# Kernel tuning notes

Hardware: AMD Instinct MI355X
Metric: run time of the kernel (lower is better)

Reference implementation:

```python
"""One inference step of a hybrid diffusion / flow-matching backbone (DEPTH layers).

Each layer: adaLN-modulated RMSNorm -> parallel head groups [grouped-query attention with
per-head q/k RMSNorm and 2-D axial rotary | multi-head latent attention with low-rank
compressed KV and decoupled 2-D rotary key], both fed by ONE combined input projection and
merged by ONE output projection -> gated residual -> adaLN-modulated RMSNorm -> SwiGLU FFN ->
gated residual. Final RMSNorm.

Context tokens form an un-noised prefix that uses the same weights, is modulated by c_ctx and
attends only to context keys (no position). Latent tokens (flattened grid, GRID_W columns)
attend in one softmax to all latent keys (2-D rotary) plus all cached context keys.

Inputs:
  x_prompt       (BATCH, SEQ, D_MODEL)            context tokens of new requests
  x_sample       (DEC_BATCH, DEC_SEQ, D_MODEL)    noisy latent tokens
  cache_k_a      (DEC_BATCH, DEPTH, PAST_LEN, N_KV_A, HEAD_DIM)  GQA context keys (normed, no rotary)
  cache_v_a      (DEC_BATCH, DEPTH, PAST_LEN, N_KV_A, HEAD_DIM)  GQA context values
  cache_ckv_b    (DEC_BATCH, DEPTH, PAST_LEN, KV_RANK)           MLA normed compressed KV latent
  cache_krope_b  (DEC_BATCH, DEPTH, PAST_LEN, ROPE_B)            MLA decoupled key (no rotary on context)
  c              (DEC_BATCH, D_MODEL)             conditioning vector of latent requests
  weights (stacked over DEPTH on the leading axis).
Outputs (tuple):
  y_prompt       (BATCH, SEQ, D_MODEL)
  y_sample       (DEC_BATCH, DEC_SEQ, D_MODEL)
  new_k_a        (BATCH, DEPTH, SEQ, N_KV_A, HEAD_DIM)
  new_v_a        (BATCH, DEPTH, SEQ, N_KV_A, HEAD_DIM)
  new_ckv_b      (BATCH, DEPTH, SEQ, KV_RANK)
  new_krope_b    (BATCH, DEPTH, SEQ, ROPE_B)
"""
import jax, jax.numpy as jnp
from jax import lax

D_MODEL = 2048
BATCH = 32
SEQ = 256
DEPTH = 4
DEC_BATCH = 4
DEC_SEQ = 2048
PAST_LEN = 256

GRID_W = 64
HEAD_DIM = 128
N_HEADS_A = 8
N_KV_A = 2
N_HEADS_B = 8
NOPE_B = 128
ROPE_B = 64
VDIM_B = 128
KV_RANK = 256
D_FF = ((8 * D_MODEL + 3 * 256 - 1) // (3 * 256)) * 256
Q_BLOCK = 128
ROPE_THETA = 10000.0
EPS = 1e-6

W_QA = N_HEADS_A * HEAD_DIM
W_KA = N_KV_A * HEAD_DIM
W_QB = N_HEADS_B * (NOPE_B + ROPE_B)
IN_COLS = W_QA + 2 * W_KA + W_QB + KV_RANK + ROPE_B
D_MIX = N_HEADS_A * HEAD_DIM + N_HEADS_B * VDIM_B


def rmsnorm(x, g):
    xf = x.astype(jnp.float32)
    y = xf * lax.rsqrt(jnp.mean(xf * xf, axis=-1, keepdims=True) + EPS)
    return (y * g.astype(jnp.float32)).astype(x.dtype)


def grid_angles(n_tokens, dim):
    n_rows = n_tokens // GRID_W
    row = jnp.repeat(jnp.arange(n_rows, dtype=jnp.float32), GRID_W)
    col = jnp.tile(jnp.arange(GRID_W, dtype=jnp.float32), n_rows)
    n_freq = dim // 4
    inv = ROPE_THETA ** (-jnp.arange(n_freq, dtype=jnp.float32) / n_freq)
    ang = jnp.concatenate([row[:, None] * inv, col[:, None] * inv], axis=-1)
    return jnp.cos(ang), jnp.sin(ang)


def apply_rope(x, cos, sin):
    xf = x.astype(jnp.float32)
    half = x.shape[-1] // 2
    x1, x2 = xf[..., :half], xf[..., half:]
    cs, sn = cos[None, :, None, :], sin[None, :, None, :]
    return jnp.concatenate([x1 * cs - x2 * sn, x2 * cs + x1 * sn], axis=-1).astype(x.dtype)


def attention(q, k, v):
    B, Lq, H, dq = q.shape
    Hk, dv = k.shape[2], v.shape[-1]
    G = H // Hk
    nb = Lq // Q_BLOCK
    qb = q.reshape(B, nb, Q_BLOCK, Hk, G, dq).transpose(1, 0, 2, 3, 4, 5)
    kf = k.astype(jnp.float32)
    vf = v.astype(jnp.float32)
    scale = dq ** -0.5

    def one_block(qblk):
        s = jnp.einsum('bqhgd,bkhd->bhgqk', qblk.astype(jnp.float32), kf) * scale
        p = jax.nn.softmax(s, axis=-1)
        return jnp.einsum('bhgqk,bkhe->bqhge', p, vf)

    out = lax.map(one_block, qb)
    return out.transpose(1, 0, 2, 3, 4, 5).reshape(B, Lq, H, dv).astype(q.dtype)


def project(h, w_in_l, qnorm_l, knorm_l, kvnorm_l):
    B, L, _ = h.shape
    p = jnp.einsum('bld,de->ble', h, w_in_l)
    o1 = W_QA
    o2 = o1 + W_KA
    o3 = o2 + W_KA
    o4 = o3 + W_QB
    o5 = o4 + KV_RANK
    q_a = rmsnorm(p[..., :o1].reshape(B, L, N_HEADS_A, HEAD_DIM), qnorm_l)
    k_a = rmsnorm(p[..., o1:o2].reshape(B, L, N_KV_A, HEAD_DIM), knorm_l)
    v_a = p[..., o2:o3].reshape(B, L, N_KV_A, HEAD_DIM)
    q_b = p[..., o3:o4].reshape(B, L, N_HEADS_B, NOPE_B + ROPE_B)
    ckv = rmsnorm(p[..., o4:o5], kvnorm_l)
    krope = p[..., o5:]
    return q_a, k_a, v_a, q_b, ckv, krope


def mla_expand(ckv, krope, w_uk_l, w_uv_l):
    B, L, _ = ckv.shape
    k_nope = jnp.einsum('blr,rn->bln', ckv, w_uk_l).reshape(B, L, N_HEADS_B, NOPE_B)
    v = jnp.einsum('blr,rn->bln', ckv, w_uv_l).reshape(B, L, N_HEADS_B, VDIM_B)
    k_r = jnp.broadcast_to(krope[:, :, None, :], (B, L, N_HEADS_B, ROPE_B))
    return jnp.concatenate([k_nope, k_r], axis=-1), v


def mix_out(o_a, o_b, w_o_l):
    B, L = o_a.shape[:2]
    o = jnp.concatenate([o_a.reshape(B, L, -1), o_b.reshape(B, L, -1)], axis=-1)
    return jnp.einsum('ble,ed->bld', o, w_o_l)


def swiglu(h, wg, wu, wd):
    a = jnp.einsum('bld,df->blf', h, wg)
    b = jnp.einsum('bld,df->blf', h, wu)
    return jnp.einsum('blf,fd->bld', jax.nn.silu(a) * b, wd)


def modulate(x, shift, scale):
    return x * (1 + scale) + shift


def setup_inputs(seed: int = 0) -> dict:
    key = jax.random.key(seed)
    ks = jax.random.split(key, 24)
    f32 = jnp.float32
    nrm = lambda k, shape, s: jax.random.normal(k, shape, f32) * s
    return {
        "x_prompt": nrm(ks[0], (BATCH, SEQ, D_MODEL), 1.0),
        "x_sample": nrm(ks[1], (DEC_BATCH, DEC_SEQ, D_MODEL), 1.0),
        "cache_k_a": nrm(ks[2], (DEC_BATCH, DEPTH, PAST_LEN, N_KV_A, HEAD_DIM), 1.0),
        "cache_v_a": nrm(ks[3], (DEC_BATCH, DEPTH, PAST_LEN, N_KV_A, HEAD_DIM), 1.0),
        "cache_ckv_b": nrm(ks[4], (DEC_BATCH, DEPTH, PAST_LEN, KV_RANK), 1.0),
        "cache_krope_b": nrm(ks[5], (DEC_BATCH, DEPTH, PAST_LEN, ROPE_B), 1.0),
        "c": nrm(ks[6], (DEC_BATCH, D_MODEL), 1.0),
        "c_ctx": nrm(ks[7], (D_MODEL,), 1.0),
        "w_ada": nrm(ks[8], (DEPTH, D_MODEL, 6 * D_MODEL), 0.5 * D_MODEL ** -0.5),
        "b_ada": nrm(ks[9], (DEPTH, 6 * D_MODEL), 0.02),
        "norm_attn": 1.0 + nrm(ks[10], (DEPTH, D_MODEL), 0.02),
        "norm_ffn": 1.0 + nrm(ks[11], (DEPTH, D_MODEL), 0.02),
        "w_in": nrm(ks[12], (DEPTH, D_MODEL, IN_COLS), D_MODEL ** -0.5),
        "qnorm_a": 1.0 + nrm(ks[13], (DEPTH, HEAD_DIM), 0.02),
        "knorm_a": 1.0 + nrm(ks[14], (DEPTH, HEAD_DIM), 0.02),
        "kvnorm_b": 1.0 + nrm(ks[15], (DEPTH, KV_RANK), 0.02),
        "w_uk_b": nrm(ks[16], (DEPTH, KV_RANK, N_HEADS_B * NOPE_B), KV_RANK ** -0.5),
        "w_uv_b": nrm(ks[17], (DEPTH, KV_RANK, N_HEADS_B * VDIM_B), KV_RANK ** -0.5),
        "w_o": nrm(ks[18], (DEPTH, D_MIX, D_MODEL), D_MIX ** -0.5),
        "w_gate": nrm(ks[19], (DEPTH, D_MODEL, D_FF), D_MODEL ** -0.5),
        "w_up": nrm(ks[20], (DEPTH, D_MODEL, D_FF), D_MODEL ** -0.5),
        "w_down": nrm(ks[21], (DEPTH, D_FF, D_MODEL), D_FF ** -0.5),
        "norm_final": 1.0 + nrm(ks[22], (D_MODEL,), 0.02),
    }


def reference(x_prompt, x_sample, cache_k_a, cache_v_a, cache_ckv_b, cache_krope_b, c,
              c_ctx, w_ada, b_ada, norm_attn, norm_ffn, w_in, qnorm_a, knorm_a, kvnorm_b,
              w_uk_b, w_uv_b, w_o, w_gate, w_up, w_down, norm_final):
    xp = x_prompt
    xs = x_sample
    cos_a, sin_a = grid_angles(xs.shape[1], HEAD_DIM)
    cos_b, sin_b = grid_angles(xs.shape[1], ROPE_B)
    silu_ctx = jax.nn.silu(c_ctx)
    silu_c = jax.nn.silu(c)
    ks_a, vs_a, ckvs_b, kropes_b = [], [], [], []

    for l in range(DEPTH):
        mc = jnp.einsum('d,de->e', silu_ctx, w_ada[l]) + b_ada[l]
        sh1, sc1, g1, sh2, sc2, g2 = jnp.split(mc, 6, axis=-1)
        h = modulate(rmsnorm(xp, norm_attn[l]), sh1, sc1)
        q_a, k_a, v_a, q_b, ckv, krope = project(h, w_in[l], qnorm_a[l], knorm_a[l], kvnorm_b[l])
        k_b, v_b = mla_expand(ckv, krope, w_uk_b[l], w_uv_b[l])
        o_a = attention(q_a, k_a, v_a)
        o_b = attention(q_b, k_b, v_b)
        xp = xp + g1 * mix_out(o_a, o_b, w_o[l])
        h = modulate(rmsnorm(xp, norm_ffn[l]), sh2, sc2)
        xp = xp + g2 * swiglu(h, w_gate[l], w_up[l], w_down[l])
        ks_a.append(k_a)
        vs_a.append(v_a)
        ckvs_b.append(ckv)
        kropes_b.append(krope)

        ms = (jnp.einsum('bd,de->be', silu_c, w_ada[l]) + b_ada[l])[:, None, :]
        sh1, sc1, g1, sh2, sc2, g2 = jnp.split(ms, 6, axis=-1)
        h = modulate(rmsnorm(xs, norm_attn[l]), sh1, sc1)
        q_a, k_a, v_a, q_b, ckv, krope = project(h, w_in[l], qnorm_a[l], knorm_a[l], kvnorm_b[l])
        q_a = apply_rope(q_a, cos_a, sin_a)
        k_a = apply_rope(k_a, cos_a, sin_a)
        q_b = jnp.concatenate([q_b[..., :NOPE_B], apply_rope(q_b[..., NOPE_B:], cos_b, sin_b)], axis=-1)
        krope = apply_rope(krope[:, :, None, :], cos_b, sin_b)[:, :, 0, :]
        k_a_all = jnp.concatenate([cache_k_a[:, l], k_a], axis=1)
        v_a_all = jnp.concatenate([cache_v_a[:, l], v_a], axis=1)
        ckv_all = jnp.concatenate([cache_ckv_b[:, l], ckv], axis=1)
        krope_all = jnp.concatenate([cache_krope_b[:, l], krope], axis=1)
        k_b, v_b = mla_expand(ckv_all, krope_all, w_uk_b[l], w_uv_b[l])
        o_a = attention(q_a, k_a_all, v_a_all)
        o_b = attention(q_b, k_b, v_b)
        xs = xs + g1 * mix_out(o_a, o_b, w_o[l])
        h = modulate(rmsnorm(xs, norm_ffn[l]), sh2, sc2)
        xs = xs + g2 * swiglu(h, w_gate[l], w_up[l], w_down[l])

    y_prompt = rmsnorm(xp, norm_final)
    y_sample = rmsnorm(xs, norm_final)
    new_k_a = jnp.stack(ks_a, axis=1)
    new_v_a = jnp.stack(vs_a, axis=1)
    new_ckv_b = jnp.stack(ckvs_b, axis=1)
    new_krope_b = jnp.stack(kropes_b, axis=1)
    return (y_prompt, y_sample, new_k_a, new_v_a, new_ckv_b, new_krope_b)
```

## Files before the change

### kernel.hip

```cpp
#include <hip/hip_runtime.h>
#include <cstdio>
#include <cstdint>


namespace pg8 {
#define PG8_LAS __attribute__((address_space(3)))
typedef unsigned short bf16_t;
typedef short bf16x8 __attribute__((ext_vector_type(8)));
typedef float f32x4 __attribute__((ext_vector_type(4)));
typedef unsigned u32x4 __attribute__((ext_vector_type(4)));
typedef int pg8_i32x4 __attribute__((ext_vector_type(4)));
constexpr int BM = 256, BK = 64, HALF = 128, HTB = HALF * BK * 2  , STAGE_BYTES = 8 * HTB, NXCD = 8, WGM = 8;

__host__ __device__ __forceinline__ int lds_byte(int r, int c) { const int st = (r >> 4) * 2 + (c >> 5), rr = r & 15, cc = c & 31, ob = rr * 64 + cc * 2; return st * 1024 + (ob ^ (((ob >> 9) & 1) << 5)); }
__host__ __device__ __forceinline__ void stage_rc(int b, int& R, int& C) { const int st = b / 1024, sb = b % 1024, swz = sb ^ (((sb >> 9) & 1) << 5); R = (st >> 1) * 16 + swz / 64; C = (st & 1) * 32 + (swz % 64) / 2; }
__host__ __device__ __forceinline__ int perm32(int rho) { const int n = rho >> 4, i = rho & 15; return 8 * (i >> 2) + 4 * n + (i & 3); }

struct Unit { int pm, pn; };
struct Gemm { const bf16_t* A; const bf16_t* Bt; int M, N, K; };

struct StaticOrder {
    int nM, nN, nwg, G, c;
    __host__ __device__ void init(int M, int N, int G_, int c_) { nM = M / BM; nN = N / BM; nwg = nM * nN; G = G_; c = c_; }
    __host__ __device__ bool next(int i, Unit& u) const {
// ... 100 lines not shown
                    int lo = __builtin_amdgcn_cvt_pk_fp8_f32(v0[0], v0[1], 0, false); lo = __builtin_amdgcn_cvt_pk_fp8_f32(v0[2], v0[3], lo, true);
                    int hi = __builtin_amdgcn_cvt_pk_fp8_f32(v1[0], v1[1], 0, false); hi = __builtin_amdgcn_cvt_pk_fp8_f32(v1[2], v1[3], hi, true);
                    *(u32x2*)(dst + ro + bj * HALF) = (u32x2){(unsigned)lo, (unsigned)hi}; } }
    }
};

struct InOrderB {
    int x, w;
    __device__ __forceinline__ bool next(int i, Unit& u) const {
        if (i >= 1) return false;
        if (w < 24) { u.pm = 8 * x + (w & 7); const int g = w >> 3; u.pn = g == 0 ? 4 : (g == 1 ? 12 : 13); return true; }
        u.pm = 8 * x + (w - 24); u.pn = 11; return true;
    }
    __device__ __forceinline__ void a_ready(const Unit&) const {}
    __device__ __forceinline__ void done(const Unit&) const {}
};
struct InOrderQ {
    int x, w;
    __device__ __forceinline__ bool next(int i, Unit& u) const {
        int f;
        if (w < 24) { if (i >= 3) return false; f = w + 24 * i; } else { if (i >= 1) return false; f = 72 + (w - 24); }
        u.pm = 8 * x + (f & 7); const int qt = f >> 3; u.pn = qt < 4 ? qt : qt + 1; return true;
    }
    __device__ __forceinline__ void a_ready(const Unit&) const {}
    __device__ __forceinline__ void done(const Unit&) const {}
};
struct UkvOrder {
    int x, p, cached;
    __device__ __forceinline__ bool next(int i, Unit& u) const {
        if (cached) { if (i >= 1) return false; u.pm = 32 + (x - 4) * 9; u.pn = p; return true; }
        const int pm = 8 * x + p;
        if (i < 8) { u.pm = pm < 32 ? pm : 32 + ((pm - 32) >> 3) * 9 + 1 + ((pm - 32) & 7); u.pn = i; return true; }
        return false;
    }
    __device__ __forceinline__ void a_ready(const Unit&) const {}
    __device__ __forceinline__ void done(const Unit&) const {}
};


template <class Epi, class Sched, bool ALIGN_EPI = false, bool SP2 = false, bool FP8 = false, int SCL_W = 0x7F7F7F7F, int SCL_A = 0x7F7F7F7F>
__device__ __forceinline__ void gemm_phase(PG8_LAS unsigned char* lds, const Gemm g, const Sched& S, const Epi& E) {
    int tid = threadIdx.x; asm volatile("" : "+v"(tid));
    const int wid = __builtin_amdgcn_readfirstlane(tid >> 6), lane = tid & 63, wr = wid >> 2, wc = wid & 3, fr = lane & 15, fq = lane >> 4;
    const int K = g.K, nt = FP8 ? K / (2 * BK) : K / BK;
    int sclw_ = SCL_W, scla_ = SCL_A; asm volatile("" : "+v"(sclw_), "+v"(scla_));
    unsigned voffA[2], voffB[2];
// ... 188 lines not shown
  if constexpr (MLA) { const int cb = hi * 32;
    const i32x8 a0 = LD32(Krs, KSWZ4(r32, cb), KSWZ4(r32, cb + 16)), a1 = LD32(Krs, KSWZ4(32 + r32, cb), KSWZ4(32 + r32, cb + 16));
    p0 = __builtin_amdgcn_mfma_scale_f32_32x32x64_f8f6f4(a0, q8[2], p0, 0, 0, 0, scl, 0, scl);
    p1 = __builtin_amdgcn_mfma_scale_f32_32x32x64_f8f6f4(a1, q8[2], p1, 0, 0, 0, scl, 0, scl); }
#undef LD32
}
template <int OFF> __device__ __forceinline__ i32x2 tr_read8(int vb) {
  i32x2 r; asm volatile("ds_read_b64_tr_b8 %0, %1 offset:%2" : "=&v"(r) : "v"(vb), "i"(OFF) : "memory"); return r;
}
__device__ __forceinline__ int v8_rd_base(int lane, int d0) { const int i16 = lane & 15, q = i16 >> 1, p = i16 & 1, g = (lane >> 4) & 1, hi = lane >> 5;
  return (32 * hi + q) * 128 + ((d0 ^ ((q >> 1) & 3)) << 5) + 16 * g + 8 * p; }
template <int BUF_OFF> __device__ __forceinline__ void pv_one(f32x16& od, int vb, const i32x8& pa, int scl) {
  const i32x2 t0 = tr_read8<BUF_OFF>(vb), t1 = tr_read8<BUF_OFF + 1024>(vb), t2 = tr_read8<BUF_OFF + 2048>(vb), t3 = tr_read8<BUF_OFF + 3072>(vb);
  asm volatile("s_waitcnt lgkmcnt(0)" ::: "memory"); SBAR();
  const i32x8 b = (i32x8){t0[0], t0[1], t1[0], t1[1], t2[0], t2[1], t3[0], t3[1]};
  od = __builtin_amdgcn_mfma_scale_f32_32x32x64_f8f6f4(pa, b, od, 0, 0, 0, scl, 0, scl);
}
template <int BUF_OFF> __device__ __forceinline__ void pv_d0(f32x16* o, const int (&vb)[4], const i32x8& pa, int scl) {
  pv_one<BUF_OFF>(o[0], vb[0], pa, scl); pv_one<BUF_OFF>(o[1], vb[1], pa, scl); pv_one<BUF_OFF>(o[2], vb[2], pa, scl); pv_one<BUF_OFF>(o[3], vb[3], pa, scl);
}

template <bool MLA, int LDK, int SDEPTH>
__device__ __forceinline__ void attn_unit(const unsigned char* __restrict__ Qn, const unsigned char* __restrict__ Qr, const unsigned char* __restrict__ Kn, const unsigned char* __restrict__ Kr,
                                          const unsigned char* __restrict__ Vh, bf16_t* __restrict__ Ob, int seq, ALAS char* lds) {
  constexpr int NQ = MLA ? 3 : 2, LDQN = 1024, LDQR = 512, LDO = 2048;
  constexpr float SCALE = MLA ? 0.07216878364870323f : 0.08838834764831845f;
  constexpr float C = SCALE * 1.4426950408889634f, THRS = THR / SCALE;
  int tid = threadIdx.x; asm volatile("" : "+v"(tid));
  const int wid = tid >> 6, lane = tid & 63, r32 = lane & 31, hi = lane >> 5;
  int scl = 0x7F7F7F7F; asm volatile("" : "+v"(scl));
  ALAS char* V_lds = lds; ALAS char* K_lds = lds + NBUF * SHM_V; ALAS char* KR_lds = lds + NBUF * SHM_V + NBUF * SHM_K + 2048;
  ALAS float* wsf = (ALAS float*)(lds + NBUF * SHM_V + NBUF * SHM_K) + wid * 64; ALAS float* li_l = wsf; ALAS float* al_l = wsf + 32;
  float m_reg = -1e30f, l_reg = 0; f32x16 o[4] = {}; i32x8 qr[NQ];
  { const unsigned char* Qw = Qn + (long)(wid * QBLK + r32) * LDQN + hi * 32;
#pragma unroll
    for (int ks = 0; ks < 2; ++ks) { const i32x4 l_ = *reinterpret_cast<const i32x4*>(Qw + ks * 64), h_ = *reinterpret_cast<const i32x4*>(Qw + ks * 64 + 16);
      qr[ks] = (i32x8){l_[0], l_[1], l_[2], l_[3], h_[0], h_[1], h_[2], h_[3]}; }
    if constexpr (MLA) { const unsigned char* Qw2 = Qr + (long)(wid * QBLK + r32) * LDQR + hi * 32;
      const i32x4 l_ = *reinterpret_cast<const i32x4*>(Qw2), h_ = *reinterpret_cast<const i32x4*>(Qw2 + 16);
      qr[2] = (i32x8){l_[0], l_[1], l_[2], l_[3], h_[0], h_[1], h_[2], h_[3]}; } }
  const int kr8 = tid >> 3, kc8 = (tid & 7) * 16;
  const int rr4 = (tid >> 2) & 63, rc4 = (tid & 3) * 16; const bool rope_thr = tid < 256;
  const int vl = (int)(uintptr_t)V_lds; const int vb0[4] = {vl + v8_rd_base(lane, 0), vl + v8_rd_base(lane, 1), vl + v8_rd_base(lane, 2), vl + v8_rd_base(lane, 3)};
  struct { i32x4 vs, ks, kr; } sr_[SDEPTH];
#define SLOAD(i, k0) do { sr_[i].vs = *reinterpret_cast<const i32x4*>(&Vh[(long)((k0) + kr8) * LDK + kc8]); sr_[i].ks = *reinterpret_cast<const i32x4*>(&Kn[(long)((k0) + kr8) * LDK + kc8]); \
    if constexpr (MLA) { if (rope_thr) sr_[i].kr = *reinterpret_cast<const i32x4*>(&Kr[(long)((k0) + rr4) * 64 + rc4]); } } while (0)
#define SWRITE(b, i) do { *(ALAS i32x4*)(V_lds + (b) * SHM_V + VSWZ8(kr8, (tid & 7))) = sr_[i].vs; *(ALAS i32x4*)(K_lds + (b) * SHM_K + KSWZ8(kr8, kc8)) = sr_[i].ks; \
// ... 17 lines not shown
      pv_d0<0>(o, vbx, pa, scl); partialSM(pB0, pB1, m_reg, mnB, alB, C, THRS);
      SWAIT(); SWRITE(wbi, SE);
      RESC(alB); __syncthreads(); kb = wbi; }
    { const int vbi = kb == 0 ? 2 : kb - 1, wbi = kb == 2 ? 0 : kb + 1; VBX(vbi);
      SBAR(); qkt<MLA>(pA0, pA1, K_lds + kb * SHM_K, KR_lds + kb * SHM_KR, qr, r32, hi, scl);
      finishSM(pB0, pB1, alB, l_reg, pa); SBAR();
      if (SDEPTH == 1 || j + 3 < NT) SLOAD(SE, (j + 1 + SDEPTH) * KVBLK); SBAR();
      pv_d0<0>(o, vbx, pa, scl); partialSM(pA0, pA1, m_reg, mnA, alA, C, THRS);
      SWAIT(); SWRITE(wbi, SO);
      RESC(alA); __syncthreads(); kb = wbi; }
  }
  { const int vbi = kb == 0 ? 2 : kb - 1; VBX(vbi);
    SBAR(); qkt<MLA>(pB0, pB1, K_lds + kb * SHM_K, KR_lds + kb * SHM_KR, qr, r32, hi, scl);
    finishSM(pA0, pA1, alA, l_reg, pa); SBAR();
    pv_d0<0>(o, vbx, pa, scl); partialSM(pB0, pB1, m_reg, mnB, alB, C, THRS); }
  __syncthreads(); RESC(alB);
  finishSM(pB0, pB1, alB, l_reg, pa); SBAR();
  { VBX(kb); pv_d0<0>(o, vbx, pa, scl); }
#undef VBX
  if (hi == 0) li_l[r32] = l_reg; asm volatile("s_waitcnt lgkmcnt(0)" ::: "memory");
  float rli[16];
#pragma unroll
  for (int r = 0; r < 16; ++r) rli[r] = __builtin_amdgcn_rcpf(li_l[crow(r, hi)]);
  bf16_t* Ow = Ob + (long)(wid * QBLK) * LDO;
#pragma unroll
  for (int r = 0; r < 16; r += 2) {
#pragma unroll
    for (int d0 = 0; d0 < 4; ++d0) {
      const float a = o[d0][r] * rli[r], b = o[d0][r + 1] * rli[r + 1];
      const float send = (lane & 1) ? a : b;
      const float recv = __uint_as_float((unsigned)__builtin_amdgcn_mov_dpp((int)__float_as_uint(send), 0xB1, 0xF, 0xF, true));
      const unsigned w = (lane & 1) ? cvtpk(recv, b) : cvtpk(a, recv);
      const int orow = crow(r + (lane & 1), hi);
      *reinterpret_cast<unsigned*>(Ow + (long)orow * LDO + d0 * 32 + (r32 & ~1)) = w;
    }
  }
  __syncthreads();
#undef SLOAD
#undef SWRITE
#undef SWAIT
#undef RESC
}
}


constexpr int NWAVES = 8;
constexpr int DM = 2048, NCTX = 8192, NLAT = 8192, MTOK = NCTX + NLAT, DEPTH = 4, NGRP = 5;
constexpr int IN_COLS = 3392, INP = 3584, DFF = 5632, NGU = 2 * DFF, KROWS = NCTX + 4 * 2304, MODW = 6 * DM;
constexpr int KCH = 32;
constexpr size_t OUT_Y = 0, OUT_KA = 33554432, OUT_VA = 41943040, OUT_CKV = 50331648, OUT_KR = 58720256, OUT_TOTAL = 60817408;
constexpr size_t MiB = 1u << 20;
constexpr size_t WS_CTL = 0, CTL_ZERO_BYTES = 1 * MiB;
constexpr size_t WS_MOD = 1 * MiB;
constexpr size_t WS_PART = 2 * MiB;
constexpr size_t WS_WIN = 32 * MiB, SZ_WIN = 14 * MiB;
constexpr size_t WS_WO = 88 * MiB, SZ_WO = 8 * MiB;
constexpr size_t WS_WGU = 120 * MiB, SZ_WGU = 44 * MiB;
constexpr size_t WS_WD = 296 * MiB, SZ_WD = 22 * MiB;
constexpr size_t WS_WUKV = 384 * MiB, SZ_WUKV = 1 * MiB;
constexpr size_t WS_X = 388 * MiB;
constexpr size_t WS_XN = 516 * MiB;
constexpr size_t WS_H = 580 * MiB;
constexpr size_t WS_QA = 756 * MiB, WS_QBN = 788 * MiB, WS_QBR = 820 * MiB, WS_O = 836 * MiB;
constexpr size_t WS_KA = 900 * MiB, SZ_KA = 9 * MiB, WS_VA = 936 * MiB, WS_CKV = 972 * MiB;
constexpr size_t WS_KR = 1008 * MiB, SZ_KR = 3 * MiB;
constexpr size_t WS_KBN = 1020 * MiB, WS_VB = 1054 * MiB;
constexpr size_t WS_WIN8 = 1088 * MiB, SZ_WIN8 = 7 * MiB;
constexpr size_t WS_XN8 = 1116 * MiB, WS_END = 1148 * MiB;
static_assert((size_t)KROWS * 256 * 2 <= SZ_KA && (size_t)KROWS * 64 * 2 <= SZ_KR && (size_t)KROWS * 1024 * 2 <= WS_VB - WS_KBN && (size_t)KCH * 4 * 5 * 12288 * 4 <= WS_WIN - WS_PART, "ws map");
constexpr int CW_BAR = 4096;
constexpr int RING_OFF = 0, RING_BYTES = 131072;
constexpr int XS_OFF = RING_BYTES;
constexpr int MISC_OFF = XS_OFF + 8192;
constexpr int PT_OFF = MISC_OFF + 256;
constexpr int LDS_BYTES = 147456;
static_assert(MISC_OFF + 128 <= LDS_BYTES && att::ATT_LDS_BYTES <= RING_BYTES, "LDS map");

#define GAS __attribute__((address_space(1)))
#define LAS __attribute__((address_space(3)))
typedef unsigned short bf16;
typedef unsigned v4u __attribute__((ext_vector_type(4)));
typedef unsigned v2u __attribute__((ext_vector_type(2)));
typedef float f32x4 __attribute__((ext_vector_type(4)));
#define LDS_WAIT() asm volatile("s_waitcnt lgkmcnt(0)" ::: "memory")
__device__ __forceinline__ unsigned pk2(float lo, float hi) { return pg8::cvt_pk_bf16(lo, hi); }
__device__ __forceinline__ float shx(float v, int lane, int m) { return __int_as_float(__builtin_amdgcn_ds_bpermute((lane ^ m) << 2, __float_as_int(v))); }
__device__ __forceinline__ float wave_sum(float v, int lane) {
#pragma unroll
    for (int o = 1; o < 64; o <<= 1) v += shx(v, lane, o);
    return v;
}
// ... 271 lines not shown
        v4u o; o.x = pk2(s[0 * 65], s[1 * 65]); o.y = pk2(s[2 * 65], s[3 * 65]); o.z = pk2(s[4 * 65], s[5 * 65]); o.w = pk2(s[6 * 65], s[7 * 65]);
        *(GAS v4u*)(WT + (size_t)dest_row<KIND>(n0 + n, row_off) * K + k0 + 8 * c) = o; }
    LDS_WAIT(); asm volatile("" ::: "memory");
}

__device__ __forceinline__ void p0_prologue(const Frame F) {
    const int tid = opaque_tid(), lane = tid & 63;
    const int gw = F.vcu * NWAVES + F.wave, NGW = F.G * NWAVES;
    const int gt = F.vcu * (NWAVES * 64) + tid, NGT = F.G * NWAVES * 64;
    LAS float* sl = (LAS float*)(F.lds);
    for (int i = tid; i < NGRP * DM; i += NWAVES * 64) { const int g = i / DM, k = i % DM; const float v = (g == 0) ? pin(F, I_CCTX)[k] : pin(F, I_C)[(g - 1) * DM + k]; sl[i] = silu_f(v); }
    __syncthreads();
    {
        float* part = (float*)(F.ws + WS_PART);
        for (int task = gw; task < DEPTH * 48 * KCH; task += NGW) {
            const int kc = task % KCH, cg = (task / KCH) % 48, l = task / (KCH * 48);
            const float* wp = pin(F, I_WADA) + ((size_t)l * DM + (size_t)kc * 64) * MODW + cg * 256 + lane * 4;
            f32x4 acc[NGRP];
#pragma unroll
            for (int g = 0; g < NGRP; ++g) acc[g] = (f32x4){0.f, 0.f, 0.f, 0.f};
            for (int k16 = 0; k16 < 64; k16 += 16) {
                f32x4 w[16];
#pragma unroll
                for (int q = 0; q < 16; ++q) w[q] = __builtin_nontemporal_load((const GAS f32x4*)(wp + (size_t)(k16 + q) * MODW));
#pragma unroll
                for (int q4 = 0; q4 < 16; q4 += 4)
#pragma unroll
                    for (int g = 0; g < NGRP; ++g) { const f32x4 s = *(const LAS f32x4*)(sl + g * DM + kc * 64 + k16 + q4);
                        acc[g] += w[q4 + 0] * s[0]; acc[g] += w[q4 + 1] * s[1]; acc[g] += w[q4 + 2] * s[2]; acc[g] += w[q4 + 3] * s[3]; }
            }
#pragma unroll
            for (int g = 0; g < NGRP; ++g) *(f32x4*)(part + (((size_t)kc * DEPTH + l) * NGRP + g) * MODW + cg * 256 + lane * 4) = acc[g];
        }
    }
    {
        __syncthreads();
        LAS float* scr = (LAS float*)(F.lds + F.wave * 16640);
        constexpr int I_IN = (DM / 64) * (IN_COLS / 64), I_O = (DM / 64) * (DM / 64), I_G = (DM / 64) * (DFF / 64), I_D = (DFF / 64) * (DM / 64), I_UK = (256 / 64) * (1024 / 64);
        constexpr int PER_L = I_IN + I_O + 2 * I_G + I_D + 2 * I_UK;
        struct TrDesc { const float* W; bf16* WT; unsigned char* W8; int K, N, kind, row_off, k0, n0; };
        auto decode = [&](int it) -> TrDesc {
            TrDesc t; const int l = it / PER_L; int r = it % PER_L;
            t.W8 = (unsigned char*)(F.ws + WS_WIN8 + (size_t)l * SZ_WIN8);
            if (r < I_IN) { t.W = pin(F, I_WIN) + (size_t)l * DM * IN_COLS; t.WT = (bf16*)(F.ws + WS_WIN + (size_t)l * SZ_WIN); t.K = DM; t.N = IN_COLS; t.kind = 1; t.row_off = 0; }
            else if ((r -= I_IN) < I_O) { t.W = pin(F, I_WO) + (size_t)l * DM * DM; t.WT = (bf16*)(F.ws + WS_WO + (size_t)l * SZ_WO); t.K = DM; t.N = DM; t.kind = 0; t.row_off = 0; }
            else if ((r -= I_O) < I_G) { t.W = pin(F, I_WG) + (size_t)l * DM * DFF; t.WT = (bf16*)(F.ws + WS_WGU + (size_t)l * SZ_WGU); t.K = DM; t.N = DFF; t.kind = 2; t.row_off = 0; }
            else if ((r -= I_G) < I_G) { t.W = pin(F, I_WU) + (size_t)l * DM * DFF; t.WT = (bf16*)(F.ws + WS_WGU + (size_t)l * SZ_WGU); t.K = DM; t.N = DFF; t.kind = 3; t.row_off = 0; }
            else if ((r -= I_G) < I_D) { t.W = pin(F, I_WD) + (size_t)l * DFF * DM; t.WT = (bf16*)(F.ws + WS_WD + (size_t)l * SZ_WD); t.K = DFF; t.N = DM; t.kind = 0; t.row_off = 0; }
            else if ((r -= I_D) < I_UK) { t.W = pin(F, I_WUK) + (size_t)l * 256 * 1024; t.WT = (bf16*)(F.ws + WS_WUKV + (size_t)l * SZ_WUKV); t.K = 256; t.N = 1024; t.kind = 0; t.row_off = 0; }
            else { r -= I_UK; t.W = pin(F, I_WUV) + (size_t)l * 256 * 1024; t.WT = (bf16*)(F.ws + WS_WUKV + (size_t)l * SZ_WUKV); t.K = 256; t.N = 1024; t.kind = 0; t.row_off = 1024; }
            const int nblk = t.N >> 6; t.k0 = 64 * (r / nblk); t.n0 = 64 * (r % nblk); return t;
        };
        const int lr = lane >> 4, lc = (lane & 15) * 4, c8 = lane & 7;
#define TR_LOAD(T, V) do { _Pragma("unroll") for (int i_ = 0; i_ < 16; ++i_) V[i_] = __builtin_nontemporal_load((const GAS f32x4*)((T).W + (size_t)((T).k0 + 4 * i_ + lr) * (T).N + (T).n0 + lc)); } while (0)
#define TR_FINISH(T, V) do { \
        _Pragma("unroll") for (int i_ = 0; i_ < 16; ++i_) { LAS float* d_ = scr + (4 * i_ + lr) * 65 + lc; d_[0] = V[i_][0]; d_[1] = V[i_][1]; d_[2] = V[i_][2]; d_[3] = V[i_][3]; } \
        LDS_WAIT(); asm volatile("" ::: "memory"); \
        _Pragma("unroll") for (int j_ = 0; j_ < 8; ++j_) { const int n_ = (T).n0 + (lane >> 3) + 8 * j_; const LAS float* s_ = scr + (8 * c8) * 65 + (lane >> 3) + 8 * j_; \
            const int dr_ = (T).kind == 1 ? win_dest(n_) : (T).kind == 2 ? ((n_ >> 7) << 8) + (n_ & 127) : (T).kind == 3 ? ((n_ >> 7) << 8) + 128 + (n_ & 127) : n_ + (T).row_off; \
            *(GAS v4u*)((T).WT + (size_t)dr_ * (T).K + (T).k0 + 8 * c8) = (v4u){pk2(s_[0 * 65], s_[1 * 65]), pk2(s_[2 * 65], s_[3 * 65]), pk2(s_[4 * 65], s_[5 * 65]), pk2(s_[6 * 65], s_[7 * 65])}; \
            if ((T).kind == 1) *(GAS v2u*)((GAS unsigned char*)(T).W8 + (size_t)dr_ * (T).K + (T).k0 + 8 * c8) = pg8::pk8_fp8(32.f * s_[0 * 65], 32.f * s_[1 * 65], 32.f * s_[2 * 65], 32.f * s_[3 * 65], 32.f * s_[4 * 65], 32.f * s_[5 * 65], 32.f * s_[6 * 65], 32.f * s_[7 * 65]);     } \
        LDS_WAIT(); asm volatile("" ::: "memory"); } while (0)
        {
            constexpr int NIT = DEPTH * PER_L;
            f32x4 va[16], vb[16]; TrDesc ta, tb; int it = gw;
            if (it < NIT) { ta = decode(it); TR_LOAD(ta, va); }
            while (it < NIT) {
                const int it1 = it + NGW, it2 = it + 2 * NGW;
                if (it1 < NIT) { tb = decode(it1); TR_LOAD(tb, vb); }
                TR_FINISH(ta, va);
                if (it1 >= NIT) break;
                if (it2 < NIT) { ta = decode(it2); TR_LOAD(ta, va); }
                TR_FINISH(tb, vb);
                it = it2;
            }
        }
#undef TR_LOAD
#undef TR_FINISH
        for (int i = gt; i < DEPTH * 49152; i += NGT) { const int l = i / 49152, q = i % 49152;
            *(GAS v4u*)((bf16*)(F.ws + WS_WIN + (size_t)l * SZ_WIN) + (size_t)IN_COLS * DM + (size_t)q * 8) = (v4u){0u, 0u, 0u, 0u}; }
    }
    for (int i = gt; i < DEPTH * 4 * 256 * 104; i += NGT) {
        const int q = i % 104, row = i / 104, j = row & 255, b = (row >> 8) & 3, l = row >> 10;
        const size_t krow = (size_t)NCTX + (size_t)b * 2304 + j, src_row = ((size_t)b * DEPTH + l) * 256 + j;
// ... 56 lines not shown
                if (MODE == 0 && l == 0) {
#pragma unroll
                    for (int j = 0; j < 4; ++j) *(v4u*)(X + (size_t)r * DM + 8 * lane + 512 * j) = (v4u){pk2(v[q][2 * j][0], v[q][2 * j][1]), pk2(v[q][2 * j][2], v[q][2 * j][3]), pk2(v[q][2 * j + 1][0], v[q][2 * j + 1][1]), pk2(v[q][2 * j + 1][2], v[q][2 * j + 1][3])};
                }
#pragma unroll
                for (int j = 0; j < 8; ++j) ss += (v[q][j][0] * v[q][j][0] + v[q][j][1] * v[q][j][1]) + (v[q][j][2] * v[q][j][2] + v[q][j][3] * v[q][j][3]);
                const float rstd = 1.0f / sqrtf(wave_sum(ss, lane) * (1.0f / DM) + 1e-6f);
                if (MODE == 2) {
#pragma unroll
                    for (int j = 0; j < 8; ++j) *(f32x4*)((float*)pin(F, 23) + OUT_Y + (size_t)r * DM + 8 * lane + 512 * (j >> 1) + 4 * (j & 1)) = v[q][j] * rstd * a[j];
                } else {
#pragma unroll
                    for (int j = 0; j < 4; ++j) { const f32x4 y0 = v[q][2 * j] * rstd * a[2 * j] + s[2 * j], y1 = v[q][2 * j + 1] * rstd * a[2 * j + 1] + s[2 * j + 1];
                        *(v4u*)(XN + (size_t)r * DM + 8 * lane + 512 * j) = (v4u){pk2(y0[0], y0[1]), pk2(y0[2], y0[3]), pk2(y1[0], y1[1]), pk2(y1[2], y1[3])};
                        if (MODE == 0) *(GAS v2u*)((GAS unsigned char*)(F.ws + WS_XN8) + (size_t)r * DM + 8 * lane + 512 * j) = pg8::pk8_fp8(y0[0], y0[1], y0[2], y0[3], y1[0], y1[1], y1[2], y1[3]); }
                } }
        }
    }
}
__device__ __forceinline__ void attn_phase(const Frame F, int l) {
    const unsigned char* Qa = (const unsigned char*)(F.ws + WS_QA); const unsigned char* Qbn = (const unsigned char*)(F.ws + WS_QBN); const unsigned char* Qbr = (const unsigned char*)(F.ws + WS_QBR);
    const unsigned char* Ka = (const unsigned char*)(F.ws + WS_KA + (size_t)l * SZ_KA); const unsigned char* Kr = (const unsigned char*)(F.ws + WS_KR + (size_t)l * SZ_KR); const unsigned char* Kbn = (const unsigned char*)(F.ws + WS_KBN);
    const unsigned char* Va = (const unsigned char*)(F.ws + WS_VA + (size_t)l * SZ_KA); const unsigned char* Vb = (const unsigned char*)(F.ws + WS_VB);
    bf16* O = (bf16*)(F.ws + WS_O);
    LAS char* lds = (LAS char*)(F.lds + RING_OFF);
    for (int pass = 0; pass < 2; ++pass)
        for (int u = F.vcu; u < 256; u += F.G) {
            const int h = pass == 0 ? ((u >> 3) & 7) : (u & 7);
            const size_t r0 = pass == 0 ? (size_t)NCTX + (size_t)(u >> 6) * 2048 + (size_t)(u & 7) * 256 : (size_t)(u >> 3) * 256;
            const size_t k0 = pass == 0 ? (size_t)NCTX + (size_t)(u >> 6) * 2304 : r0;
            const int seq = pass == 0 ? 2304 : 256;
            att::attn_unit<true, 1024, 2>(Qbn + r0 * 1024 + h * 128, Qbr + r0 * 512 + h * 64, Kbn + k0 * 1024 + h * 128, Kr + k0 * 64, Vb + k0 * 1024 + h * 128, O + r0 * 2048 + 1024 + h * 128, seq, lds);
        }
    for (int pass = 0; pass < 2; ++pass)
        for (int u = F.vcu; u < 256; u += F.G) {
            const int h = pass == 0 ? ((u >> 3) & 7) : (u & 7);
            const size_t r0 = pass == 0 ? (size_t)NCTX + (size_t)(u >> 6) * 2048 + (size_t)(u & 7) * 256 : (size_t)(u >> 3) * 256;
            const size_t k0 = pass == 0 ? (size_t)NCTX + (size_t)(u >> 6) * 2304 : r0;
            const int seq = pass == 0 ? 2304 : 256;
            att::attn_unit<false, 256, 2>(Qa + r0 * 1024 + h * 128, nullptr, Ka + k0 * 256 + (h >> 2) * 128, nullptr, Va + k0 * 256 + (h >> 2) * 128, O + r0 * 2048 + h * 128, seq, lds);
        }
}

enum { PH_PRO = 0, PH_MOD = 1, PH_L0 = 2, PH_PER_L = 8, PH_FINAL = PH_L0 + PH_PER_L * DEPTH, N_PH = PH_FINAL + 1 };
__global__ void __launch_bounds__(NWAVES * 64, 2) mk_fwd(Args args) {
    extern __shared__ __attribute__((aligned(16))) unsigned char lds[];
    Frame F;
    F.lds = (LAS unsigned char*)lds;
    volatile LAS unsigned* MISC = (volatile LAS unsigned*)(F.lds + MISC_OFF);
    F.wave = __builtin_amdgcn_readfirstlane((int)threadIdx.x >> 6);
    F.G = gridDim.x; { const int bx = blockIdx.x; F.vcu = (F.G % 8 == 0) ? (bx % 8) * (F.G / 8) + bx / 8 : bx; }
    F.ws = (GAS unsigned char*)args.ws;
    for (int u = threadIdx.x; u < (LDS_BYTES - MISC_OFF) / 4; u += NWAVES * 64) ((LAS unsigned*)(F.lds + MISC_OFF))[u] = 0u;
    __syncthreads();
    const int lo = args.ph_lo, hi = args.ph_hi;
    unsigned* barw = (unsigned*)(args.ws + WS_CTL) + CW_BAR;
    XcdBarrier bar; bar.bar = barw; bar.x = 0; bar.st = nullptr;
    if (hi - lo > 1) bar = xcd_barrier_post(barw, MISC + 8);
#define IN(k) (lo <= (k) && (k) < hi)
#define SEAM(k) do { if (IN(k) && IN((k) + 1)) { XcdBarrier b_ = bar; GAS unsigned* bw_ = (GAS unsigned*)b_.bar; volatile LAS unsigned* st_ = b_.st; \
    asm volatile("" : "+s"(bw_), "+s"(b_.x), "+s"(st_)); b_.bar = (unsigned*)bw_; b_.st = st_; xcd_barrier(b_); } } while (0)

    if (IN(PH_PRO)) p0_prologue(fresh(F));
// ... 30 lines not shown
                    pg8::gemm_phase<pg8::EpiUkv, pg8::UkvOrder, true, true>(P.lds + RING_OFF, g, S, E);
                }
            } else {
                { pg8::Gemm g{(const bf16*)(P.ws + WS_XN), (const bf16*)(P.ws + WS_WIN + (size_t)l * SZ_WIN), MTOK, INP, DM}; pg8::StaticOrder S; S.init(MTOK, INP, P.G, (int)blockIdx.x);
                  pg8::EpiIn E; E.lds = P.lds; E.ws = P.ws; E.l = l; E.pn_base = 0;
                  pg8::gemm_phase<pg8::EpiIn, pg8::StaticOrder, true, true>(P.lds + RING_OFF, g, S, E); }
            }
        }
        SEAM(pb + 1);
        if (IN(pb + 2)) {
            const Frame P = fresh(F);
            if (P.G != 256) {
                int kukv = 256; asm volatile("" : "+s"(kukv));
                pg8::Gemm g{(const bf16*)(P.ws + WS_CKV + (size_t)l * SZ_KA), (const bf16*)(P.ws + WS_WUKV + (size_t)l * SZ_WUKV), KROWS, 2048, kukv}; pg8::StaticOrder S; S.init(KROWS, 2048, P.G, (int)blockIdx.x);
                pg8::EpiUkv E{(unsigned char*)(P.ws + WS_KBN), (unsigned char*)(P.ws + WS_VB)};
                pg8::gemm_phase<pg8::EpiUkv, pg8::StaticOrder, true, true>(P.lds + RING_OFF, g, S, E);
            }
        }
        if (F.G != 256) SEAM(pb + 2);
        if (IN(pb + 3)) attn_phase(fresh(F), l);
        SEAM(pb + 3);
        if (IN(pb + 4)) {
            const Frame P = fresh(F);
            pg8::Gemm g{(const bf16*)(P.ws + WS_O), (const bf16*)(P.ws + WS_WO + (size_t)l * SZ_WO), MTOK, DM, DM}; pg8::StaticOrder S; S.init(MTOK, DM, P.G, (int)blockIdx.x);
            pg8::EpiRes E{(bf16*)(P.ws + WS_X), (const float*)(P.ws + WS_MOD) + (size_t)l * NGRP * MODW + 2 * DM};
            pg8::gemm_phase<pg8::EpiRes, pg8::StaticOrder, true, true>(P.lds + RING_OFF, g, S, E);
        }
        SEAM(pb + 4);
        if (IN(pb + 5)) norm_phase<1>(fresh(F), l);
        SEAM(pb + 5);
        if (IN(pb + 6)) {
            const Frame P = fresh(F);
            pg8::Gemm g{(const bf16*)(P.ws + WS_XN), (const bf16*)(P.ws + WS_WGU + (size_t)l * SZ_WGU), MTOK, NGU, DM}; pg8::StaticOrder S; S.init(MTOK, NGU, P.G, (int)blockIdx.x);
            pg8::EpiSwiglu E{(bf16*)(P.ws + WS_H)};
            { const int g_ = ((int)blockIdx.x >> 3) & 3; if (g_ == 1) __builtin_amdgcn_s_sleep(16); else if (g_ == 2) __builtin_amdgcn_s_sleep(32); else if (g_ == 3) __builtin_amdgcn_s_sleep(48); }
            pg8::gemm_phase<pg8::EpiSwiglu, pg8::StaticOrder, true, true>(P.lds + RING_OFF, g, S, E);
        }
        SEAM(pb + 6);
        if (IN(pb + 7)) {
            const Frame P = fresh(F);
            pg8::Gemm g{(const bf16*)(P.ws + WS_H), (const bf16*)(P.ws + WS_WD + (size_t)l * SZ_WD), MTOK, DM, DFF}; pg8::StaticOrder S; S.init(MTOK, DM, P.G, (int)blockIdx.x);
            pg8::EpiRes E{(bf16*)(P.ws + WS_X), (const float*)(P.ws + WS_MOD) + (size_t)l * NGRP * MODW + 5 * DM};
            pg8::gemm_phase<pg8::EpiRes, pg8::StaticOrder, true, true>(P.lds + RING_OFF, g, S, E);
        }
        SEAM(pb + 7);
    }
    if (IN(PH_FINAL)) norm_phase<2>(fresh(F), 0);
#undef IN
#undef SEAM
// ... 31 lines not shown
```

Before: 6.097 ms.

## Run latent-token output projection in FP8 with attention writing FP8 outputs

Attention for the latent pass now writes its outputs as scaled FP8 into a spare workspace buffer when the grid has 256 blocks. The output-projection weights also get an FP8 transposed copy during weight prep. The output projection is then split: the latent half of the rows uses an FP8 GEMM and the context half stays bf16, each scheduled with a new fixed half-order. Weight-transpose loads also drop their nontemporal hints. The goal is to halve operand bandwidth and raise MFMA throughput for the largest O-projection, at the cost of lower precision on those activations.

```diff
diff --git a/kernel.hip b/kernel.hip
--- a/kernel.hip
+++ b/kernel.hip
@@ -146,6 +146,12 @@
         if (w < 24) { if (i >= 3) return false; f = w + 24 * i; } else { if (i >= 1) return false; f = 72 + (w - 24); }
         u.pm = 8 * x + (f & 7); const int qt = f >> 3; u.pn = qt < 4 ? qt : qt + 1; return true;
     }
+    __device__ __forceinline__ void a_ready(const Unit&) const {}
+    __device__ __forceinline__ void done(const Unit&) const {}
+};
+struct HalfOrder {
+    int x, w, half;
+    __device__ __forceinline__ bool next(int i, Unit& u) const { if (i >= 1) return false; u.pm = 32 * half + 4 * x + (w & 3); u.pn = w >> 2; return true; }
     __device__ __forceinline__ void a_ready(const Unit&) const {}
     __device__ __forceinline__ void done(const Unit&) const {}
 };
@@ -380,7 +386,7 @@
 
 template <bool MLA, int LDK, int SDEPTH>
 __device__ __forceinline__ void attn_unit(const unsigned char* __restrict__ Qn, const unsigned char* __restrict__ Qr, const unsigned char* __restrict__ Kn, const unsigned char* __restrict__ Kr,
-                                          const unsigned char* __restrict__ Vh, bf16_t* __restrict__ Ob, int seq, ALAS char* lds) {
+                                          const unsigned char* __restrict__ Vh, bf16_t* __restrict__ Ob, unsigned char* __restrict__ Ob8, bool o8, int seq, ALAS char* lds) {
   constexpr int NQ = MLA ? 3 : 2, LDQN = 1024, LDQR = 512, LDO = 2048;
   constexpr float SCALE = MLA ? 0.07216878364870323f : 0.08838834764831845f;
   constexpr float C = SCALE * 1.4426950408889634f, THRS = THR / SCALE;
@@ -444,7 +450,7 @@
   float rli[16];
 #pragma unroll
   for (int r = 0; r < 16; ++r) rli[r] = __builtin_amdgcn_rcpf(li_l[crow(r, hi)]);
-  bf16_t* Ow = Ob + (long)(wid * QBLK) * LDO;
+  bf16_t* Ow = Ob + (long)(wid * QBLK) * LDO; unsigned char* Ow8 = Ob8 + (long)(wid * QBLK) * LDO;
 #pragma unroll
   for (int r = 0; r < 16; r += 2) {
 #pragma unroll
@@ -452,9 +458,10 @@
       const float a = o[d0][r] * rli[r], b = o[d0][r + 1] * rli[r + 1];
       const float send = (lane & 1) ? a : b;
       const float recv = __uint_as_float((unsigned)__builtin_amdgcn_mov_dpp((int)__float_as_uint(send), 0xB1, 0xF, 0xF, true));
-      const unsigned w = (lane & 1) ? cvtpk(recv, b) : cvtpk(a, recv);
+      const float lo_ = (lane & 1) ? recv : a, hi_ = (lane & 1) ? b : recv;
       const int orow = crow(r + (lane & 1), hi);
-      *reinterpret_cast<unsigned*>(Ow + (long)orow * LDO + d0 * 32 + (r32 & ~1)) = w;
+      if (o8) *reinterpret_cast<unsigned short*>(Ow8 + (long)orow * LDO + d0 * 32 + (r32 & ~1)) = (unsigned short)__builtin_amdgcn_cvt_pk_fp8_f32(16.0f * lo_, 16.0f * hi_, 0, false);
+      else *reinterpret_cast<unsigned*>(Ow + (long)orow * LDO + d0 * 32 + (r32 & ~1)) = cvtpk(lo_, hi_);
     }
   }
   __syncthreads();
@@ -488,7 +495,8 @@
 constexpr size_t WS_KR = 1008 * MiB, SZ_KR = 3 * MiB;
 constexpr size_t WS_KBN = 1020 * MiB, WS_VB = 1054 * MiB;
 constexpr size_t WS_WIN8 = 1088 * MiB, SZ_WIN8 = 7 * MiB;
-constexpr size_t WS_XN8 = 1116 * MiB, WS_END = 1148 * MiB;
+constexpr size_t WS_WO8 = 1148 * MiB, SZ_WO8 = 4 * MiB;
+constexpr size_t WS_XN8 = 1116 * MiB, WS_END = 1164 * MiB;
 static_assert((size_t)KROWS * 256 * 2 <= SZ_KA && (size_t)KROWS * 64 * 2 <= SZ_KR && (size_t)KROWS * 1024 * 2 <= WS_VB - WS_KBN && (size_t)KCH * 4 * 5 * 12288 * 4 <= WS_WIN - WS_PART, "ws map");
 constexpr int CW_BAR = 4096;
 constexpr int RING_OFF = 0, RING_BYTES = 131072;
@@ -806,7 +814,7 @@
             for (int k16 = 0; k16 < 64; k16 += 16) {
                 f32x4 w[16];
 #pragma unroll
-                for (int q = 0; q < 16; ++q) w[q] = __builtin_nontemporal_load((const GAS f32x4*)(wp + (size_t)(k16 + q) * MODW));
+                for (int q = 0; q < 16; ++q) w[q] = *(const GAS f32x4*)(wp + (size_t)(k16 + q) * MODW);
 #pragma unroll
                 for (int q4 = 0; q4 < 16; q4 += 4)
 #pragma unroll
@@ -827,7 +835,7 @@
             TrDesc t; const int l = it / PER_L; int r = it % PER_L;
             t.W8 = (unsigned char*)(F.ws + WS_WIN8 + (size_t)l * SZ_WIN8);
             if (r < I_IN) { t.W = pin(F, I_WIN) + (size_t)l * DM * IN_COLS; t.WT = (bf16*)(F.ws + WS_WIN + (size_t)l * SZ_WIN); t.K = DM; t.N = IN_COLS; t.kind = 1; t.row_off = 0; }
-            else if ((r -= I_IN) < I_O) { t.W = pin(F, I_WO) + (size_t)l * DM * DM; t.WT = (bf16*)(F.ws + WS_WO + (size_t)l * SZ_WO); t.K = DM; t.N = DM; t.kind = 0; t.row_off = 0; }
+            else if ((r -= I_IN) < I_O) { t.W = pin(F, I_WO) + (size_t)l * DM * DM; t.WT = (bf16*)(F.ws + WS_WO + (size_t)l * SZ_WO); t.W8 = (unsigned char*)(F.ws + WS_WO8 + (size_t)l * SZ_WO8); t.K = DM; t.N = DM; t.kind = 4; t.row_off = 0; }
             else if ((r -= I_O) < I_G) { t.W = pin(F, I_WG) + (size_t)l * DM * DFF; t.WT = (bf16*)(F.ws + WS_WGU + (size_t)l * SZ_WGU); t.K = DM; t.N = DFF; t.kind = 2; t.row_off = 0; }
             else if ((r -= I_G) < I_G) { t.W = pin(F, I_WU) + (size_t)l * DM * DFF; t.WT = (bf16*)(F.ws + WS_WGU + (size_t)l * SZ_WGU); t.K = DM; t.N = DFF; t.kind = 3; t.row_off = 0; }
             else if ((r -= I_G) < I_D) { t.W = pin(F, I_WD) + (size_t)l * DFF * DM; t.WT = (bf16*)(F.ws + WS_WD + (size_t)l * SZ_WD); t.K = DFF; t.N = DM; t.kind = 0; t.row_off = 0; }
@@ -836,14 +844,14 @@
             const int nblk = t.N >> 6; t.k0 = 64 * (r / nblk); t.n0 = 64 * (r % nblk); return t;
         };
         const int lr = lane >> 4, lc = (lane & 15) * 4, c8 = lane & 7;
-#define TR_LOAD(T, V) do { _Pragma("unroll") for (int i_ = 0; i_ < 16; ++i_) V[i_] = __builtin_nontemporal_load((const GAS f32x4*)((T).W + (size_t)((T).k0 + 4 * i_ + lr) * (T).N + (T).n0 + lc)); } while (0)
+#define TR_LOAD(T, V) do { _Pragma("unroll") for (int i_ = 0; i_ < 16; ++i_) V[i_] = *(const GAS f32x4*)((T).W + (size_t)((T).k0 + 4 * i_ + lr) * (T).N + (T).n0 + lc); } while (0)
 #define TR_FINISH(T, V) do { \
         _Pragma("unroll") for (int i_ = 0; i_ < 16; ++i_) { LAS float* d_ = scr + (4 * i_ + lr) * 65 + lc; d_[0] = V[i_][0]; d_[1] = V[i_][1]; d_[2] = V[i_][2]; d_[3] = V[i_][3]; } \
         LDS_WAIT(); asm volatile("" ::: "memory"); \
         _Pragma("unroll") for (int j_ = 0; j_ < 8; ++j_) { const int n_ = (T).n0 + (lane >> 3) + 8 * j_; const LAS float* s_ = scr + (8 * c8) * 65 + (lane >> 3) + 8 * j_; \
             const int dr_ = (T).kind == 1 ? win_dest(n_) : (T).kind == 2 ? ((n_ >> 7) << 8) + (n_ & 127) : (T).kind == 3 ? ((n_ >> 7) << 8) + 128 + (n_ & 127) : n_ + (T).row_off; \
             *(GAS v4u*)((T).WT + (size_t)dr_ * (T).K + (T).k0 + 8 * c8) = (v4u){pk2(s_[0 * 65], s_[1 * 65]), pk2(s_[2 * 65], s_[3 * 65]), pk2(s_[4 * 65], s_[5 * 65]), pk2(s_[6 * 65], s_[7 * 65])}; \
-            if ((T).kind == 1) *(GAS v2u*)((GAS unsigned char*)(T).W8 + (size_t)dr_ * (T).K + (T).k0 + 8 * c8) = pg8::pk8_fp8(32.f * s_[0 * 65], 32.f * s_[1 * 65], 32.f * s_[2 * 65], 32.f * s_[3 * 65], 32.f * s_[4 * 65], 32.f * s_[5 * 65], 32.f * s_[6 * 65], 32.f * s_[7 * 65]);     } \
+            if ((T).kind == 1 || (T).kind == 4) *(GAS v2u*)((GAS unsigned char*)(T).W8 + (size_t)dr_ * (T).K + (T).k0 + 8 * c8) = pg8::pk8_fp8(32.f * s_[0 * 65], 32.f * s_[1 * 65], 32.f * s_[2 * 65], 32.f * s_[3 * 65], 32.f * s_[4 * 65], 32.f * s_[5 * 65], 32.f * s_[6 * 65], 32.f * s_[7 * 65]);     } \
         LDS_WAIT(); asm volatile("" ::: "memory"); } while (0)
         {
             constexpr int NIT = DEPTH * PER_L;
@@ -946,7 +954,7 @@
     const unsigned char* Qa = (const unsigned char*)(F.ws + WS_QA); const unsigned char* Qbn = (const unsigned char*)(F.ws + WS_QBN); const unsigned char* Qbr = (const unsigned char*)(F.ws + WS_QBR);
     const unsigned char* Ka = (const unsigned char*)(F.ws + WS_KA + (size_t)l * SZ_KA); const unsigned char* Kr = (const unsigned char*)(F.ws + WS_KR + (size_t)l * SZ_KR); const unsigned char* Kbn = (const unsigned char*)(F.ws + WS_KBN);
     const unsigned char* Va = (const unsigned char*)(F.ws + WS_VA + (size_t)l * SZ_KA); const unsigned char* Vb = (const unsigned char*)(F.ws + WS_VB);
-    bf16* O = (bf16*)(F.ws + WS_O);
+    bf16* O = (bf16*)(F.ws + WS_O); unsigned char* O8 = (unsigned char*)(F.ws + WS_XN8);
     LAS char* lds = (LAS char*)(F.lds + RING_OFF);
     for (int pass = 0; pass < 2; ++pass)
         for (int u = F.vcu; u < 256; u += F.G) {
@@ -954,7 +962,7 @@
             const size_t r0 = pass == 0 ? (size_t)NCTX + (size_t)(u >> 6) * 2048 + (size_t)(u & 7) * 256 : (size_t)(u >> 3) * 256;
             const size_t k0 = pass == 0 ? (size_t)NCTX + (size_t)(u >> 6) * 2304 : r0;
             const int seq = pass == 0 ? 2304 : 256;
-            att::attn_unit<true, 1024, 2>(Qbn + r0 * 1024 + h * 128, Qbr + r0 * 512 + h * 64, Kbn + k0 * 1024 + h * 128, Kr + k0 * 64, Vb + k0 * 1024 + h * 128, O + r0 * 2048 + 1024 + h * 128, seq, lds);
+            att::attn_unit<true, 1024, 2>(Qbn + r0 * 1024 + h * 128, Qbr + r0 * 512 + h * 64, Kbn + k0 * 1024 + h * 128, Kr + k0 * 64, Vb + k0 * 1024 + h * 128, O + r0 * 2048 + 1024 + h * 128, O8 + r0 * 2048 + 1024 + h * 128, pass == 0 && F.G == 256, seq, lds);
         }
     for (int pass = 0; pass < 2; ++pass)
         for (int u = F.vcu; u < 256; u += F.G) {
@@ -962,7 +970,7 @@
             const size_t r0 = pass == 0 ? (size_t)NCTX + (size_t)(u >> 6) * 2048 + (size_t)(u & 7) * 256 : (size_t)(u >> 3) * 256;
             const size_t k0 = pass == 0 ? (size_t)NCTX + (size_t)(u >> 6) * 2304 : r0;
             const int seq = pass == 0 ? 2304 : 256;
-            att::attn_unit<false, 256, 2>(Qa + r0 * 1024 + h * 128, nullptr, Ka + k0 * 256 + (h >> 2) * 128, nullptr, Va + k0 * 256 + (h >> 2) * 128, O + r0 * 2048 + h * 128, seq, lds);
+            att::attn_unit<false, 256, 2>(Qa + r0 * 1024 + h * 128, nullptr, Ka + k0 * 256 + (h >> 2) * 128, nullptr, Va + k0 * 256 + (h >> 2) * 128, O + r0 * 2048 + h * 128, O8 + r0 * 2048 + h * 128, pass == 0 && F.G == 256, seq, lds);
         }
 }
 
@@ -1039,9 +1047,17 @@
         SEAM(pb + 3);
         if (IN(pb + 4)) {
             const Frame P = fresh(F);
-            pg8::Gemm g{(const bf16*)(P.ws + WS_O), (const bf16*)(P.ws + WS_WO + (size_t)l * SZ_WO), MTOK, DM, DM}; pg8::StaticOrder S; S.init(MTOK, DM, P.G, (int)blockIdx.x);
             pg8::EpiRes E{(bf16*)(P.ws + WS_X), (const float*)(P.ws + WS_MOD) + (size_t)l * NGRP * MODW + 2 * DM};
-            pg8::gemm_phase<pg8::EpiRes, pg8::StaticOrder, true, true>(P.lds + RING_OFF, g, S, E);
+            if (P.G == 256) {
+                const int bx = (int)blockIdx.x;
+                { pg8::Gemm g{(const bf16*)(P.ws + WS_XN8), (const bf16*)(P.ws + WS_WO8 + (size_t)l * SZ_WO8), MTOK, DM, DM}; pg8::HalfOrder S{bx & 7, bx >> 3, 1};
+                  pg8::gemm_phase<pg8::EpiRes, pg8::HalfOrder, true, true, true, 0x7A7A7A7A, 0x7B7B7B7B>(P.lds + RING_OFF, g, S, E); }
+                { pg8::Gemm g{(const bf16*)(P.ws + WS_O), (const bf16*)(P.ws + WS_WO + (size_t)l * SZ_WO), MTOK, DM, DM}; pg8::HalfOrder S{bx & 7, bx >> 3, 0};
+                  pg8::gemm_phase<pg8::EpiRes, pg8::HalfOrder, true, true>(P.lds + RING_OFF, g, S, E); }
+            } else {
+                pg8::Gemm g{(const bf16*)(P.ws + WS_O), (const bf16*)(P.ws + WS_WO + (size_t)l * SZ_WO), MTOK, DM, DM}; pg8::StaticOrder S; S.init(MTOK, DM, P.G, (int)blockIdx.x);
+                pg8::gemm_phase<pg8::EpiRes, pg8::StaticOrder, true, true>(P.lds + RING_OFF, g, S, E);
+            }
         }
         SEAM(pb + 4);
         if (IN(pb + 5)) norm_phase<1>(fresh(F), l);
```

Result: no change. 6.013 ms (-1.4%).
